# Kernel tuning notes

Hardware: AMD Instinct MI355X
Metric: run time of the kernel (lower is better)

## Reference

```python
"""One inference step of a 4-layer hybrid autoregressive decoder trunk with parallel head groups.

Each layer is a single sandwich-normed mixer sub-layer:
  h = RMSNorm_pre(x);  z = h @ w_in  (one combined input projection), columns split into
    dilated sliding-window attention group: q, k, v (8 heads x 128) + SiLU gate (1024)
    Conformer convolution group: GLU value/gate pair (512 each) + SiLU gate (512)
    memory cross-attention group: q (4 heads x 128) + SiLU gate (512); k/v from mem
  each branch output is multiplied by SiLU(its gate), the three are concatenated (2048)
  and mapped by one output projection;  x <- x + RMSNorm_post(out).

Inputs:
  x_prompt (BATCH, SEQ, D_MODEL), x_sample (DEC_BATCH, DEC_SEQ, D_MODEL),
  mem_prompt (BATCH, N_MEM, D_MODEL),
  cache_attn_k, cache_attn_v (DEPTH, DEC_BATCH, min(WIN, PAST_LEN), N_ATT_HEADS, HEAD_DIM)
      last window rows of keys / values (positions PAST_LEN-L .. PAST_LEN-1),
  state_conv (DEPTH, DEC_BATCH, CONV_K-1, CONV_CH)  last GLU outputs fed to the depthwise conv,
  cache_mem_k, cache_mem_v (DEPTH, DEC_BATCH, N_MEM, N_X_HEADS, HEAD_DIM)  memory keys / values,
  then the weights.
Returns the tuple
  (y_prompt (BATCH, SEQ, D_MODEL),
   y_sample (DEC_BATCH, DEC_SEQ, D_MODEL),
   attn_k_prompt, attn_v_prompt (DEPTH, BATCH, min(WIN, SEQ), N_ATT_HEADS, HEAD_DIM),
   conv_prompt (DEPTH, BATCH, CONV_K-1, CONV_CH),
   mem_k_prompt, mem_v_prompt (DEPTH, BATCH, N_MEM, N_X_HEADS, HEAD_DIM),
   attn_k_sample, attn_v_sample (DEPTH, DEC_BATCH, min(WIN, PAST_LEN), N_ATT_HEADS, HEAD_DIM),
   conv_sample (DEPTH, DEC_BATCH, CONV_K-1, CONV_CH)).
"""
import numpy as np
import jax
import jax.numpy as jnp
from jax import lax

D_MODEL = 2048
BATCH = 2
SEQ = 4096
DEPTH = 4
DEC_BATCH = 8
DEC_SEQ = 8
PAST_LEN = 16384

N_MEM = 256
HEAD_DIM = 128
ATT_W = D_MODEL // 2
N_ATT_HEADS = ATT_W // HEAD_DIM
DIL_PATTERNS = ((128, 1), (512, 4), (2048, 16))
WIN = max(w for w, _ in DIL_PATTERNS)
N_BUCKETS = 32
MAX_DIST = WIN
CONV_CH = D_MODEL // 4
CONV_K = 31
X_W = D_MODEL // 4
N_X_HEADS = X_W // HEAD_DIM
MIX_W = ATT_W + CONV_CH + X_W
IN_SIZES = (ATT_W, ATT_W, ATT_W, ATT_W, CONV_CH, CONV_CH, CONV_CH, X_W, X_W)
IN_W = sum(IN_SIZES)
SPLIT_AT = tuple(int(s) for s in np.cumsum(IN_SIZES)[:-1])
Q_BLOCK = 128
EPS = 1e-6
NEG = -1e30
SCALE = HEAD_DIM ** -0.5


def t5_bucket(dist):
    dist = np.asarray(dist)
    max_exact = N_BUCKETS // 2
    large = max_exact + (np.log(np.maximum(dist, 1) / max_exact)
                         / np.log(MAX_DIST / max_exact) * (N_BUCKETS - max_exact)).astype(np.int32)
    large = np.minimum(large, N_BUCKETS - 1)
    return np.where(dist < max_exact, dist, large).astype(np.int32)


def rms_norm(x, g):
    xf = x.astype(jnp.float32)
    y = xf * lax.rsqrt(jnp.mean(xf * xf, axis=-1, keepdims=True) + EPS)
    return (y * g.astype(jnp.float32)).astype(x.dtype)


def layer_norm(x, g, b):
    xf = x.astype(jnp.float32)
    mu = jnp.mean(xf, axis=-1, keepdims=True)
    var = jnp.mean(jnp.square(xf - mu), axis=-1, keepdims=True)
    y = (xf - mu) * lax.rsqrt(var + EPS) * g.astype(jnp.float32) + b.astype(jnp.float32)
    return y.astype(x.dtype)


def heads(t, n):
    return t.reshape(t.shape[:-1] + (n, HEAD_DIM))


def dilated_attention(q, k_src, v_src, base, lo, rel_bias):
    """q: (B,Q,H,Dh); k_src/v_src: (B,L,H,Dh); base: (Q,) index of each query's own row in k_src;
    rows with index < lo do not exist. For each (window, dilation) pattern the query reads the
    rows at distances 0, d, 2d, ..., window (gathered by stride); the pattern outputs are merged
    with weights proportional to their softmax denominators."""
    outs, lses = [], []
    for w, d in DIL_PATTERNS:
        offs = np.arange(w // d + 1) * d
        bias = rel_bias[t5_bucket(offs)].T.astype(jnp.float32)
        idx = base[:, None] - offs[None, :]
        valid = idx >= lo
        idx = jnp.maximum(idx, 0)
        kg = jnp.take(k_src, idx, axis=1)
        vg = jnp.take(v_src, idx, axis=1)
        logits = jnp.einsum('bqhd,bqjhd->bqhj', q, kg,
                            preferred_element_type=jnp.float32) * SCALE + bias
        logits = jnp.where(valid[None, :, None, :], logits, NEG)
        m = jnp.max(logits, axis=-1, keepdims=True)
        p = jnp.exp(logits - m)
        s = jnp.sum(p, axis=-1, keepdims=True)
        outs.append(jnp.einsum('bqhj,bqjhd->bqhd', p, vg.astype(jnp.float32)) / s)
        lses.append((m + jnp.log(s))[..., 0])
    wts = jax.nn.softmax(jnp.stack(lses, axis=0), axis=0)
    o = sum(wts[i][..., None] * outs[i] for i in range(len(DIL_PATTERNS)))
    return o.astype(q.dtype)


def dilated_attention_prompt(q, k, v, rel_bias):
    B, S, H, Dh = q.shape
    pad = jnp.zeros((B, WIN, H, Dh), k.dtype)
    kp = jnp.concatenate([pad, k], axis=1)
    vp = jnp.concatenate([pad, v], axis=1)
    base = WIN + jnp.arange(Q_BLOCK)

    def block(b):
        q0 = b * Q_BLOCK
        qb = lax.dynamic_slice_in_dim(q, q0, Q_BLOCK, axis=1)
        ks = lax.dynamic_slice_in_dim(kp, q0, WIN + Q_BLOCK, axis=1)
        vs = lax.dynamic_slice_in_dim(vp, q0, WIN + Q_BLOCK, axis=1)
        return dilated_attention(qb, ks, vs, base, WIN - q0, rel_bias)

    out = lax.map(block, jnp.arange(S // Q_BLOCK))
    return out.transpose(1, 0, 2, 3, 4).reshape(B, S, H, Dh)


def dilated_attention_sample(q, k_new, v_new, k_buf, v_buf, rel_bias):
    L = k_buf.shape[1]
    k_src = jnp.concatenate([k_buf, k_new], axis=1)
    v_src = jnp.concatenate([v_buf, v_new], axis=1)
    base = L + jnp.arange(q.shape[1])
    o = dilated_attention(q, k_src, v_src, base, 0, rel_bias)
    return o, k_src[:, -L:], v_src[:, -L:]


def causal_dwconv(u_ext, w, b):
    y = lax.conv_general_dilated(u_ext, w[:, None, :].astype(u_ext.dtype), window_strides=(1,),
                                 padding='VALID', dimension_numbers=('NWC', 'WIO', 'NWC'),
                                 feature_group_count=u_ext.shape[-1])
    return y + b


def conv_tail(c, g, b, w_pw2):
    return jax.nn.silu(layer_norm(c, g, b)) @ w_pw2


def cross_attention(q, mk, mv):
    logits = jnp.einsum('bthd,bmhd->bhtm', q, mk, preferred_element_type=jnp.float32) * SCALE
    p = jax.nn.softmax(logits, axis=-1)
    o = jnp.einsum('bhtm,bmhd->bthd', p, mv.astype(jnp.float32))
    return o.astype(q.dtype)


def mix_out(x, a, c, m, gate_att, gate_conv, gate_mem, w_out, g_post):
    y = jnp.concatenate([a * jax.nn.silu(gate_att), c * jax.nn.silu(gate_conv),
                         m * jax.nn.silu(gate_mem)], axis=-1) @ w_out
    return x + rms_norm(y, g_post)


def setup_inputs(seed: int = 0) -> dict:
    key = jax.random.key(seed)
    ks = jax.random.split(key, 20)
    n = jax.random.normal
    l_buf = min(WIN, PAST_LEN)
    return {
        'x_prompt': n(ks[0], (BATCH, SEQ, D_MODEL), jnp.float32),
        'x_sample': n(ks[1], (DEC_BATCH, DEC_SEQ, D_MODEL), jnp.float32),
        'mem_prompt': n(ks[2], (BATCH, N_MEM, D_MODEL), jnp.float32),
        'cache_attn_k': n(ks[3], (DEPTH, DEC_BATCH, l_buf, N_ATT_HEADS, HEAD_DIM), jnp.float32),
        'cache_attn_v': n(ks[4], (DEPTH, DEC_BATCH, l_buf, N_ATT_HEADS, HEAD_DIM), jnp.float32),
        'state_conv': 0.5 * n(ks[5], (DEPTH, DEC_BATCH, CONV_K - 1, CONV_CH), jnp.float32),
        'cache_mem_k': n(ks[6], (DEPTH, DEC_BATCH, N_MEM, N_X_HEADS, HEAD_DIM), jnp.float32),
        'cache_mem_v': n(ks[7], (DEPTH, DEC_BATCH, N_MEM, N_X_HEADS, HEAD_DIM), jnp.float32),
        'rel_bias': 0.1 * n(ks[8], (N_BUCKETS, N_ATT_HEADS), jnp.float32),
        'norm_pre_g': 1.0 + 0.02 * n(ks[9], (DEPTH, D_MODEL), jnp.float32),
        'w_in': n(ks[10], (DEPTH, D_MODEL, IN_W), jnp.float32) * D_MODEL ** -0.5,
        'w_dw': n(ks[11], (DEPTH, CONV_K, CONV_CH), jnp.float32) * CONV_K ** -0.5,
        'b_dw': 0.01 * n(ks[12], (DEPTH, CONV_CH), jnp.float32),
        'ln_conv_g': 1.0 + 0.02 * n(ks[13], (DEPTH, CONV_CH), jnp.float32),
        'ln_conv_b': 0.02 * n(ks[14], (DEPTH, CONV_CH), jnp.float32),
        'w_pw2': n(ks[15], (DEPTH, CONV_CH, CONV_CH), jnp.float32) * CONV_CH ** -0.5,
        'w_mem_kv': n(ks[16], (DEPTH, D_MODEL, 2 * X_W), jnp.float32) * D_MODEL ** -0.5,
        'w_out': n(ks[17], (DEPTH, MIX_W, D_MODEL), jnp.float32) * MIX_W ** -0.5,
        'norm_post_g': 1.0 + 0.02 * n(ks[18], (DEPTH, D_MODEL), jnp.float32),
    }


def reference(x_prompt, x_sample, mem_prompt, cache_attn_k, cache_attn_v, state_conv,
              cache_mem_k, cache_mem_v, rel_bias, norm_pre_g, w_in, w_dw, b_dw,
              ln_conv_g, ln_conv_b, w_pw2, w_mem_kv, w_out, norm_post_g):
    xp, xs = x_prompt, x_sample
    bp, s_len, _ = xp.shape
    bs, t_len, _ = xs.shape
    l_prompt = min(WIN, s_len)
    akp, avp, cvp, mkp, mvp, aks, avs, cvs = [], [], [], [], [], [], [], []
    for li in range(DEPTH):
        qa, ka, va, ga, uv, ug, gc, qm, gm = jnp.split(
            rms_norm(xp, norm_pre_g[li]) @ w_in[li], SPLIT_AT, axis=-1)
        qa, ka, va = heads(qa, N_ATT_HEADS), heads(ka, N_ATT_HEADS), heads(va, N_ATT_HEADS)
        a = dilated_attention_prompt(qa, ka, va, rel_bias).reshape(bp, s_len, ATT_W)
        u = uv * jax.nn.sigmoid(ug)
        u_ext = jnp.concatenate([jnp.zeros((bp, CONV_K - 1, CONV_CH), u.dtype), u], axis=1)
        c = conv_tail(causal_dwconv(u_ext, w_dw[li], b_dw[li]), ln_conv_g[li], ln_conv_b[li], w_pw2[li])
        mk, mv = jnp.split(mem_prompt @ w_mem_kv[li], 2, axis=-1)
        mk, mv = heads(mk, N_X_HEADS), heads(mv, N_X_HEADS)
        m = cross_attention(heads(qm, N_X_HEADS), mk, mv).reshape(bp, s_len, X_W)
        akp.append(ka[:, -l_prompt:])
        avp.append(va[:, -l_prompt:])
        cvp.append(u_ext[:, -(CONV_K - 1):])
        mkp.append(mk)
        mvp.append(mv)
        xp = mix_out(xp, a, c, m, ga, gc, gm, w_out[li], norm_post_g[li])

        qa, ka, va, ga, uv, ug, gc, qm, gm = jnp.split(
            rms_norm(xs, norm_pre_g[li]) @ w_in[li], SPLIT_AT, axis=-1)
        qa, ka, va = heads(qa, N_ATT_HEADS), heads(ka, N_ATT_HEADS), heads(va, N_ATT_HEADS)
        a, k_buf, v_buf = dilated_attention_sample(qa, ka, va, cache_attn_k[li], cache_attn_v[li], rel_bias)
        a = a.reshape(bs, t_len, ATT_W)
        u = uv * jax.nn.sigmoid(ug)
        u_ext = jnp.concatenate([state_conv[li].astype(u.dtype), u], axis=1)
        c = conv_tail(causal_dwconv(u_ext, w_dw[li], b_dw[li]), ln_conv_g[li], ln_conv_b[li], w_pw2[li])
        m = cross_attention(heads(qm, N_X_HEADS), cache_mem_k[li], cache_mem_v[li]).reshape(bs, t_len, X_W)
        aks.append(k_buf)
        avs.append(v_buf)
        cvs.append(u_ext[:, -(CONV_K - 1):])
        xs = mix_out(xs, a, c, m, ga, gc, gm, w_out[li], norm_post_g[li])

    return (xp, xs, jnp.stack(akp), jnp.stack(avp), jnp.stack(cvp), jnp.stack(mkp), jnp.stack(mvp),
            jnp.stack(aks), jnp.stack(avs), jnp.stack(cvs))
```

## Files before the change

kernel.hip:

```cpp
#include <hip/hip_runtime.h>
#include <hip/hip_cooperative_groups.h>
#include <cstdio>
#include <cstdint>
namespace cg = cooperative_groups;

constexpr int DM = 2048, BATCH = 2, SEQ = 4096, DEPTH = 4, DB = 8, DS = 8;
constexpr int NMEM = 256, HD = 128, ATT_W = 1024, NH = 8, WIN = 2048;
constexpr int CCH = 512, CK = 31, XW = 512, NXH = 4, MIXW = 2048, INW = 6656;
constexpr int MP = BATCH * SEQ;
constexpr int MS = DB * DS;
constexpr int MT = MP + MS;
constexpr int MPAD = 8448;
constexpr float EPS = 1e-6f;
constexpr float SCALE = 0.08838834764831845f, LOG2E = 1.4426950408889634f, QS = SCALE * LOG2E;
constexpr int NT = 512;
constexpr int LDS_BYTES = 155648;

__device__ const unsigned char BUCKET[3][129] = {
 {0,1,2,3,4,5,6,7,8,9,10,11,12,13,14,15,16,16,16,16,16,16,17,17,17,17,17,17,17,17,18,18,18,18,18,18,18,18,18,18,19,19,19,19,19,19,19,19,19,19,19,19,19,19,20,20,20,20,20,20,20,20,20,20,20,20,20,20,20,20,20,20,20,21,21,21,21,21,21,21,21,21,21,21,21,21,21,21,21,21,21,21,21,21,21,21,21,21,21,22,22,22,22,22,22,22,22,22,22,22,22,22,22,22,22,22,22,22,22,22,22,22,22,22,22,22,22,22,22},
 {0,4,8,12,16,16,17,17,18,18,19,19,19,19,20,20,20,20,20,21,21,21,21,21,21,22,22,22,22,22,22,22,22,22,23,23,23,23,23,23,23,23,23,23,23,23,24,24,24,24,24,24,24,24,24,24,24,24,24,24,24,24,25,25,25,25,25,25,25,25,25,25,25,25,25,25,25,25,25,25,25,25,25,26,26,26,26,26,26,26,26,26,26,26,26,26,26,26,26,26,26,26,26,26,26,26,26,26,26,26,26,26,26,27,27,27,27,27,27,27,27,27,27,27,27,27,27,27,27},
 {0,16,18,19,20,21,21,22,22,23,23,23,24,24,24,24,25,25,25,25,25,26,26,26,26,26,26,26,26,27,27,27,27,27,27,27,27,27,27,28,28,28,28,28,28,28,28,28,28,28,28,28,29,29,29,29,29,29,29,29,29,29,29,29,29,29,29,29,29,29,30,30,30,30,30,30,30,30,30,30,30,30,30,30,30,30,30,30,30,30,30,30,30,30,30,31,31,31,31,31,31,31,31,31,31,31,31,31,31,31,31,31,31,31,31,31,31,31,31,31,31,31,31,31,31,31,31,31,31}};

typedef unsigned short bf16_t;
typedef unsigned v4u __attribute__((ext_vector_type(4)));
// ... 291 lines not shown
    for (int i = 0; i < 32; ++i) wv[i] = __builtin_nontemporal_load(W + (size_t)(k0 + 2 * i + (lane >> 5)) * N + n0 + (lane & 31));
#pragma unroll
    for (int i = 0; i < 32; ++i) { const int kk = 2 * i + (lane >> 5); float v = wv[i]; if (g) v *= g[k0 + kk]; scr[kk * 33 + (lane & 31)] = v; }
    asm volatile("s_waitcnt lgkmcnt(0)" ::: "memory");
    const int c = lane & 7;
#pragma unroll
    for (int j = 0; j < 4; ++j) { const int n = (lane >> 3) + 8 * j; const float* s = scr + (8 * c) * 33 + n;
        v4u o; o.x = pk2(s[0 * 33], s[1 * 33]); o.y = pk2(s[2 * 33], s[3 * 33]); o.z = pk2(s[4 * 33], s[5 * 33]); o.w = pk2(s[6 * 33], s[7 * 33]);
        *(v4u*)(WT + (size_t)(d0 + n) * K + k0 + 8 * c) = o; }
    asm volatile("s_waitcnt lgkmcnt(0)" ::: "memory");
}

constexpr int I_IN = (DM / 64) * (INW / 32), I_OUT = (MIXW / 64) * (DM / 32), I_PW = (CCH / 64) * (CCH / 32), I_MKV = (DM / 64) * (1024 / 32);
constexpr int W_ITEMS = I_IN + I_OUT + I_PW;
constexpr size_t CH4 = (size_t)(WIN - DS) * 1024 / 4;
constexpr int C_ITEMS = (int)((size_t)DEPTH * DB * CH4 / 1024);
static_assert((size_t)C_ITEMS * 1024 == (size_t)DEPTH * DB * CH4, "cache shift items");
__device__ __forceinline__ void w_item(int L, int r, float* scr, int lane) {
  if (r < I_IN) { transpose_item(KIN(I_WIN) + (size_t)L * DM * INW, KIN(I_GPRE) + L * DM, DM, INW, WIN_L(L), scr, r, lane, true); return; } r -= I_IN;
  if (r < I_OUT) { transpose_item(KIN(I_WOUT) + (size_t)L * MIXW * DM, nullptr, MIXW, DM, WSP(bf16_t, W_WOUT) + (size_t)L * DM * MIXW, scr, r, lane, false); return; } r -= I_OUT;
  transpose_item(KIN(I_WPW) + (size_t)L * CCH * CCH, nullptr, CCH, CCH, WSP(bf16_t, W_WPW) + (size_t)L * CCH * CCH, scr, r, lane, false);
}
__device__ __forceinline__ void c_item(int q, int lane) {
  const f4* ck = (const f4*)KIN(I_CK); const f4* cv = (const f4*)KIN(I_CV); f4* ok = (f4*)(KOUT() + O_AKS); f4* ov = (f4*)(KOUT() + O_AVS);
  const size_t i0 = (size_t)q * 1024; const size_t lb = i0 / CH4, r0 = i0 % CH4;
  const size_t so = lb * ((size_t)WIN * 256) + DS * 256 + r0 + lane, dof = lb * ((size_t)WIN * 256) + r0 + lane;
  f4 a[8], b[8];
#pragma unroll
  for (int h = 0; h < 2; ++h) {
#pragma unroll
    for (int j = 0; j < 8; ++j) { a[j] = __builtin_nontemporal_load(ck + so + (h * 8 + j) * 64); b[j] = __builtin_nontemporal_load(cv + so + (h * 8 + j) * 64); }
#pragma unroll
    for (int j = 0; j < 8; ++j) { __builtin_nontemporal_store(a[j], ok + dof + (h * 8 + j) * 64); __builtin_nontemporal_store(b[j], ov + dof + (h * 8 + j) * 64); } }
}
static_assert(CH4 % 1024 == 0, "cache shift item size");
constexpr int NSLOT_W = 3312;
__device__ __forceinline__ void ph_filler(int li, int vs0, int nv, int nvs, float* lds_f, int wave_s) {
  OPAQUE_IDS
  const int lane = tid_ & 63; float* scr = lds_f + wave_s * (64 * 33);
  constexpr int CQ = C_ITEMS / DEPTH;
  for (int v = vs0; v < vs0 + nv; ++v) {
    if (li + 1 < DEPTH) for (int r = v; r < W_ITEMS; r += nvs) w_item(li + 1, r, scr, lane);
#ifndef COPY_IN_PROLOGUE
    for (int q = v; q < CQ; q += nvs) c_item(li * CQ + q, lane);
#endif
  }
}
static_assert(C_ITEMS % DEPTH == 0, "cache shift quarter");

__device__ __forceinline__ void ph_prologue(float* lds_f, int wave_s) {
  OPAQUE_IDS
  const int lane = tid_ & 63, wave = tid_ >> 6;
  float* scr = lds_f + wave * (64 * 33);
  for (int it = GW; it < W_ITEMS + DEPTH * I_MKV; it += NGW) {
    if (it < W_ITEMS) w_item(0, it, scr, lane);
    else { const int r = it - W_ITEMS, L = r / I_MKV; transpose_item(KIN(I_WMKV) + (size_t)L * DM * 1024, nullptr, DM, 1024, WSP(bf16_t, W_WMKV) + (size_t)L * 1024 * DM, scr, r % I_MKV, lane, false); }
  }
#ifdef COPY_IN_PROLOGUE
  for (int q = GW; q < C_ITEMS; q += NGW) c_item(q, lane);
#endif
  { const float* mem_prompt = KIN(I_MEM); bf16_t* memb = WSP(bf16_t, W_MEMB);
    for (size_t i = GT; i < (size_t)512 * DM; i += NGT) memb[i] = (bf16_t)f2bf(mem_prompt[i]); }
  {
    const f4* ck = (const f4*)KIN(I_CMK); const f4* cv = (const f4*)KIN(I_CMV); unsigned long long* ok = WSP(unsigned long long, W_CMKB); unsigned long long* ov = WSP(unsigned long long, W_CMVB);
    for (size_t i = GT; i < (size_t)DEPTH * DB * NMEM * 512 / 4; i += NGT) { const f4 a = ck[i], b = cv[i];
      ok[i] = (unsigned long long)pk2(a[0], a[1]) | ((unsigned long long)pk2(a[2], a[3]) << 32); ov[i] = (unsigned long long)pk2(b[0], b[1]) | ((unsigned long long)pk2(b[2], b[3]) << 32); } }
  {
    const float* xp = KIN(I_XP); const float* xs = KIN(I_XS); bf16_t* xa = WSP(bf16_t, W_XA);
    for (int w = MT + GW; w < MPAD; w += NGW) { unsigned long long* o = (unsigned long long*)(xa + (size_t)w * DM); for (int j = 0; j < 8; ++j) o[lane + 64 * j] = 0ull; }
#define PR_XR(w) ((const f4*)(((w) < MP) ? xp + (size_t)(w) * DM : xs + (size_t)((w) - MP) * DM))
    int w = GW;
    if (w < MT) {
      f4 v[8];
#pragma unroll
      for (int j = 0; j < 8; ++j) v[j] = PR_XR(w)[lane + 64 * j];
      for (;;) {
        const int wn = w + NGW; const bool more = wn < MT; f4 vn[8];
        if (more) {
#pragma unroll
          for (int j = 0; j < 8; ++j) vn[j] = PR_XR(wn)[lane + 64 * j]; }
        float s = 0.f;
#pragma unroll
        for (int j = 0; j < 8; ++j) s += (v[j][0] * v[j][0] + v[j][1] * v[j][1]) + (v[j][2] * v[j][2] + v[j][3] * v[j][3]);
        const float rstd = rsqrtf(wave_sum(s) / DM + EPS); unsigned long long* o = (unsigned long long*)(xa + (size_t)w * DM);
#pragma unroll
        for (int j = 0; j < 8; ++j) o[lane + 64 * j] = (unsigned long long)pk2(v[j][0] * rstd, v[j][1] * rstd) | ((unsigned long long)pk2(v[j][2] * rstd, v[j][3] * rstd) << 32);
        if (!more) break;
        w = wn;
#pragma unroll
        for (int j = 0; j < 8; ++j) v[j] = vn[j];
      }
    }
#undef PR_XR
  }
  {
    const float* st = KIN(I_ST); float* o = KOUT() + O_CVS;
    for (size_t i = GT; i < (size_t)DEPTH * DB * 22 * CCH; i += NGT) { const size_t lb = i / (22 * CCH), r = i % (22 * CCH); o[lb * 30 * CCH + r] = st[lb * 30 * CCH + 8 * CCH + r]; } }
}

namespace att {
using bf16x8 = __attribute__((ext_vector_type(8))) short;
using s16x4  = __attribute__((ext_vector_type(4))) short;
using f32x16 = __attribute__((ext_vector_type(16))) float;
using u32x4  = __attribute__((ext_vector_type(4))) unsigned;
using f32x8  = __attribute__((ext_vector_type(8))) float;
constexpr int TBL_N = 192, TBL_O = 32, LDS_TBL = 131072, LDS_WSF = LDS_TBL + 3 * NH * TBL_N * 4;
static_assert(LDS_WSF + 8 * 128 * 4 <= LDS_MISC && LDS_MISC + 64 <= LDS_BYTES, "attention LDS map");
constexpr float THR = 4.f;
#define KSWZ(row, colB) ((row) * 256 + ((colB) ^ (((row) & 7) << 4)))
#define SBAR() __builtin_amdgcn_sched_barrier(0)
__device__ __forceinline__ int crow(int r, int hi) { return (r & 3) + 8 * (r >> 2) + 4 * hi; }
__device__ __forceinline__ unsigned cvtpk(float lo, float hi) { unsigned r; asm volatile("v_cvt_pk_bf16_f32 %0, %1, %2" : "=v"(r) : "v"(lo), "v"(hi)); return r; }
__device__ __forceinline__ int v_st(int k, int c) { const int kk = (k & ~0xC) | ((k & 4) << 1) | ((k & 8) >> 1); return ((kk >> 3) * 4 + (c >> 5)) * 512 + ((kk & 7) * 32 + (c & 31)) * 2; }
__device__ __forceinline__ int v_rd_base(int lane) { return ((lane & 3) << 3) | (((lane >> 2) & 3) << 6) | (((lane >> 4) & 1) << 5) | (((lane >> 5) & 1) << 8); }
constexpr int v_rd_off(int d0, int ks, int half) { return d0 * 512 + ks * 4096 + half * 2048; }
template <int OFF> __device__ __forceinline__ s16x4 tr_read(int vb) { s16x4 r; asm volatile("ds_read_b64_tr_b16 %0, %1 offset:%2" : "=&v"(r) : "v"(vb), "i"(OFF) : "memory"); return r; }
template <int D0> __device__ __forceinline__ void pv_one(f32x16& od, int vb, bf16x8 pa0, bf16x8 pa1) {
  const s16x4 l0 = tr_read<v_rd_off(D0, 0, 0)>(vb), h0 = tr_read<v_rd_off(D0, 0, 1)>(vb), l1 = tr_read<v_rd_off(D0, 1, 0)>(vb), h1 = tr_read<v_rd_off(D0, 1, 1)>(vb);
  asm volatile("s_waitcnt lgkmcnt(0)" ::: "memory"); SBAR();
#define PK(L, H) (bf16x8){L[0], L[1], L[2], L[3], H[0], H[1], H[2], H[3]}
  od = __builtin_amdgcn_mfma_f32_32x32x16_bf16(pa0, PK(l0, h0), od, 0, 0, 0);
  od = __builtin_amdgcn_mfma_f32_32x32x16_bf16(pa1, PK(l1, h1), od, 0, 0, 0);
#undef PK
}
__device__ __forceinline__ bf16x8 tobf(f32x8 x) { u32x4 w = {cvtpk(x[0], x[1]), cvtpk(x[2], x[3]), cvtpk(x[4], x[5]), cvtpk(x[6], x[7])}; return __builtin_bit_cast(bf16x8, w); }

struct Task {
  int row0, rstep, head;
  const bf16_t *Kb, *Vb;
  const float *Kc, *Vc, *Kn, *Vn;
  int q0, t0, pat, pend, nrows, rs;
};
template <bool SAMPLE, bool CROSS, int OUT>
__device__ __forceinline__ void wave_task(char* lds, int wave, int lane_in, const Task& T) {
  int lane = lane_in; asm volatile("" : "+v"(lane));
  const int r32 = lane & 31, hi = lane >> 5, rsub = lane >> 4, ch = lane & 15;
  char* Kl = lds + wave * 16384; char* Vl = Kl + 8192;
  float* wsf = (float*)(lds + LDS_WSF) + wave * 128;
  const int vb = (int)(unsigned)(uintptr_t)Vl + v_rd_base(lane);
  bf16x8 qr[8];
  { const bf16_t* Q0 = CROSS ? WSP(bf16_t, W_QMB) + (size_t)T.row0 * 512 + T.head * HD : WSP(bf16_t, W_QB) + (size_t)T.row0 * 1024 + T.head * HD; const int qstride = T.rstep * (CROSS ? 512 : 1024);
#pragma unroll
    for (int d0 = 0; d0 < 8; ++d0) qr[d0] = *(const bf16x8*)(Q0 + r32 * qstride + d0 * 16 + hi * 8); }
  float m_reg = -1e30f, l_reg = 0.f; f32x16 o[4] = {};
  const int RS = CROSS ? 1024 : T.rs;
  bf16x8 kst[8], vst[8];
  const int loff = rsub * RS + ch * 16;
#define LOAD_T(t) do { const char* kp_ = (const char*)T.Kb + (size_t)(t) * (32 * RS) + loff; const char* vp_ = (const char*)T.Vb + (size_t)(t) * (32 * RS) + loff; \
    _Pragma("unroll") for (int c = 0; c < 8; ++c) { kst[c] = *(const bf16x8*)(kp_ + c * 4 * RS); vst[c] = *(const bf16x8*)(vp_ + c * 4 * RS); } } while (0)
#define WRITE_T() do { _Pragma("unroll") for (int c = 0; c < 8; ++c) { *(bf16x8*)(Kl + KSWZ(4 * c + rsub, ch * 16)) = kst[c]; *(bf16x8*)(Vl + v_st(4 * c + rsub, ch * 8)) = vst[c]; } } while (0)
#define DIRECT_TILE(d, t) do { _Pragma("unroll") for (int c = 0; c < 8; ++c) { const int row = 4 * c + rsub; int pos = T.q0 + (32 * (t) + row - 128) * (d); pos = pos < 0 ? 0 : (pos > WIN + DS - 1 ? WIN + DS - 1 : pos); \
      const float* kr = (CROSS || pos < WIN) ? T.Kc + (size_t)pos * (CROSS ? 512 : 1024) : T.Kn + (size_t)(pos - DS) * 1024; const float* vr = (CROSS || pos < WIN) ? T.Vc + (size_t)pos * (CROSS ? 512 : 1024) : T.Vn + (size_t)(pos - DS) * 1024; \
      const f32x8 kf = *(const f32x8*)(kr + ch * 8), vf = *(const f32x8*)(vr + ch * 8); *(bf16x8*)(Kl + KSWZ(row, ch * 16)) = tobf(kf); *(bf16x8*)(Vl + v_st(row, ch * 8)) = tobf(vf); if ((c & 3) == 3) SBAR(); } } while (0)
  constexpr int NTL = CROSS ? NMEM / 32 : 5;
  int pi = T.pat, t = SAMPLE ? 0 : T.t0;
  if constexpr (!SAMPLE) LOAD_T(t);
  for (;;) {
    if constexpr (!SAMPLE) WRITE_T();
    else { if constexpr (CROSS) { const int q0s = 128; (void)q0s; }
           const int d = CROSS ? 1 : (pi == 0 ? 1 : pi == 1 ? 4 : 16); DIRECT_TILE(d, t); }
    int pin = pi, tn = t + 1;
    if (tn >= NTL) { tn = 0; pin = pi + 1; }
    const bool more = (SAMPLE && !CROSS) ? (pin < T.pend) : (tn != 0);
    if constexpr (!SAMPLE) { if (more) LOAD_T(tn); }
    f32x16 p0 = {};
#pragma unroll
    for (int d0 = 0; d0 < 8; ++d0) { const bf16x8 a = *(const bf16x8*)(Kl + KSWZ(r32, (d0 * 16 + hi * 8) * 2)); p0 = __builtin_amdgcn_mfma_f32_32x32x16_bf16(a, qr[d0], p0, 0, 0, 0); }
    if constexpr (!CROSS) { const float* tp = (const float*)(lds + LDS_TBL) + (pi * NH + T.head) * TBL_N + TBL_O + 32 * t + 4 * hi - (SAMPLE ? 0 : r32);
#pragma unroll
// ... 95 lines not shown
  for (int tk = t_lo + slot; tk < t_hi; tk += nslots) {
    att::Task T{}; T.rstep = 1; T.t0 = 0; T.pat = 0; T.q0 = 128;
    if (tk < NTASK_P) {
      const int h = tk & 3, rt = tk >> 2, b = rt >> 7; const size_t kvo = ((size_t)li * 512 + b * NMEM) * 512 + h * HD;
      T.row0 = rt * 32; T.head = h; T.Kb = WSP(bf16_t, W_MKB) + kvo; T.Vb = WSP(bf16_t, W_MVB) + kvo; T.nrows = 32;
      att::wave_task<false, true, 0>(lds, wave, lane, T);
    } else {
      const int h = (tk - NTASK_P) & 3, b = (tk - NTASK_P) >> 2; const size_t kvo = ((size_t)(li * DB + b) * NMEM) * 512 + h * HD;
      T.row0 = MP + b * DS; T.head = h; T.Kb = WSP(bf16_t, W_CMKB) + kvo; T.Vb = WSP(bf16_t, W_CMVB) + kvo; T.nrows = DS;
      att::wave_task<false, true, 0>(lds, wave, lane, T);
    }
  }
}
__device__ __forceinline__ void ph_attn1(int li, char* lds, int wave_s) {
  OPAQUE_IDS
  const int lane = tid_ & 63, wave = wave_s;
  { const int x = bid_ & 7, j = (bid_ >> 3) * 8 + wave;
    for (int jj = j; jj < 256; jj += (nb_ >> 3) * 8) { const int bh = 2 * x + (jj >> 7), qt = jj & 127;
      { att::Task T = prompt_task(0, bh >> 3, bh & 7, 0, qt * 32); att::wave_task<false, false, 1>(lds, wave, lane, T); }
      { att::Task T = prompt_task(1, bh >> 3, bh & 7, qt >> 5, (qt & 31) * 32); att::wave_task<false, false, 1>(lds, wave, lane, T); } } }
  if (wave < 4) { for (int tk = bid_ * 4 + wave; tk < 2 * DB * NH * DS; tk += nb_ * 4) { const int pat = tk & 1, q = tk >> 1;
      att::Task T = sample_task(li, q >> 6, (q >> 3) & 7, q & 7, pat, pat + 1); att::wave_task<true, false, 1>(lds, wave, lane, T); } }
  else cross_tasks(li, lds, wave, lane, 0, (MP / 32) * NXH, bid_ * 4 + (wave - 4), nb_ * 4);
}
__device__ __forceinline__ void ph_attn2(int li, char* lds, int wave_s) {
  OPAQUE_IDS
  const int lane = tid_ & 63, wave = wave_s;
  const int x = bid_ & 7, j = (bid_ >> 3) * 8 + wave;
  for (int jj = j; jj < 256; jj += (nb_ >> 3) * 8) { const int bh = 2 * x + (jj >> 7), r16 = (jj >> 3) & 15, it = jj & 7;
    att::Task T = prompt_task(2, bh >> 3, bh & 7, r16, it * 32);
    att::wave_task<false, false, 2>(lds, wave, lane, T); }
  { const int vb_ = (bid_ + nb_ - 66 % nb_) % nb_;
    for (int q = vb_ * 8 + wave; q < DB * NH * DS; q += nb_ * 8) { att::Task T = sample_task(li, q >> 6, (q >> 3) & 7, q & 7, 2, 3); att::wave_task<true, false, 2>(lds, wave, lane, T); } }
  { const int vb2 = (bid_ + nb_ - 130 % nb_) % nb_;
    if (wave == 0) cross_tasks(li, lds, wave, lane, (MP / 32) * NXH, (MP / 32) * NXH + DB * NXH, vb2, nb_); }
}
__device__ __forceinline__ void ph_conv_tiles(int li, char* lds, int wave_s) {
  OPAQUE_IDS
  const int c = tid_, lane = tid_ & 63, wave = tid_ >> 6;
  const float* u = WSP(float, W_U); const float* state = KIN(I_ST) + (size_t)li * DB * 30 * CCH; const float* wdw = KIN(I_WDW) + (size_t)li * CK * CCH;
  const float* lg = KIN(I_LNG) + li * CCH; const float* lb = KIN(I_LNB) + li * CCH; bf16_t* cact = WSP(bf16_t, W_CACT);
  float* tile = (float*)lds;
  for (int tl = bid_; tl < MP / 32 + DB; tl += nb_) {
    const bool samp = tl >= MP / 32;
    const int ntok = samp ? DS : 32;
    float win[62];
    if (!samp) { const int t0 = (tl * 32) & (SEQ - 1); const float* ub = u + (size_t)(tl * 32 - 30) * CCH + c;
#pragma unroll
      for (int k = 0; k < 62; ++k) win[k] = (t0 - 30 + k >= 0) ? ub[(size_t)k * CCH] : 0.f; }
    else { const int b = tl - MP / 32; const float* sb = state + (size_t)b * 30 * CCH + c; const float* ub = u + (size_t)(MP + b * DS) * CCH + c;
#pragma unroll
      for (int k = 0; k < 62; ++k) win[k] = (k < 30) ? sb[(size_t)k * CCH] : (k < 30 + DS ? ub[(size_t)(k - 30) * CCH] : 0.f); }
    float w[CK];
#pragma unroll
    for (int k = 0; k < CK; ++k) w[k] = wdw[k * CCH + c];
    const float bias = KIN(I_BDW)[li * CCH + c];
    __syncthreads();
#pragma unroll
    for (int t = 0; t < 32; ++t) { if (t < ntok) { float a = bias;
#pragma unroll
      for (int k = 0; k < CK; ++k) a += w[k] * win[t + k];
      tile[t * CCH + c] = a; } }
    __syncthreads();
#pragma unroll
    for (int j = 0; j < 4; ++j) { const int t = wave * 4 + j;
      if (t < ntok) {
        const f4 v0 = *(const f4*)(tile + t * CCH + lane * 8), v1 = *(const f4*)(tile + t * CCH + lane * 8 + 4);
        const float mean = wave_sum((v0[0] + v0[1]) + (v0[2] + v0[3]) + (v1[0] + v1[1]) + (v1[2] + v1[3])) * (1.f / CCH);
        const f4 d0 = v0 - mean, d1 = v1 - mean;
        const float rstd = rsqrtf(wave_sum((d0[0] * d0[0] + d0[1] * d0[1]) + (d0[2] * d0[2] + d0[3] * d0[3]) + (d1[0] * d1[0] + d1[1] * d1[1]) + (d1[2] * d1[2] + d1[3] * d1[3])) * (1.f / CCH) + EPS);
        const f4 g0 = *(const f4*)(lg + lane * 8), g1 = *(const f4*)(lg + lane * 8 + 4), b0 = *(const f4*)(lb + lane * 8), b1 = *(const f4*)(lb + lane * 8 + 4);
        const f4 y0 = d0 * rstd * g0 + b0, y1 = d1 * rstd * g1 + b1;
        v4u o; o.x = pk2(silu(y0[0]), silu(y0[1])); o.y = pk2(silu(y0[2]), silu(y0[3])); o.z = pk2(silu(y1[0]), silu(y1[1])); o.w = pk2(silu(y1[2]), silu(y1[3]));
        const size_t row = samp ? (size_t)MP + (tl - MP / 32) * DS + t : (size_t)tl * 32 + t;
        *(v4u*)(cact + row * CCH + lane * 8) = o; } }
  }
  __syncthreads();
}

__device__ __forceinline__ void ph_postpre(int li, int wave_s) {
  OPAQUE_IDS
  const int lane = tid_ & 63;
  const bf16_t* y = WSP(bf16_t, W_Y); const float* ysq = WSP(float, W_YSQ);
  float* xcur = WSP(float, W_XCUR); bf16_t* xa = WSP(bf16_t, W_XA); float* out = KOUT(); const float* xp = KIN(I_XP); const float* xs = KIN(I_XS);
  f4 gv[8];
  { const f4* g = (const f4*)(KIN(I_GPOST) + li * DM);
#pragma unroll
    for (int j = 0; j < 8; ++j) gv[j] = g[lane + 64 * j]; }
#define PP_XR(w) ((const f4*)((li == 0) ? (((w) < MP) ? xp + (size_t)(w) * DM : xs + (size_t)((w) - MP) * DM) : xcur + (size_t)(w) * DM))
#define PP_LOAD(w, X, Y, Q) do { const f4* xr_ = PP_XR(w); const unsigned long long* yr_ = (const unsigned long long*)(y + (size_t)(w) * DM); Q = ysq[(size_t)(w) * 32 + (lane & 31)]; \
    _Pragma("unroll") for (int j = 0; j < 8; ++j) { X[j] = xr_[lane + 64 * j]; Y[j] = yr_[lane + 64 * j]; } } while (0)
  int w = GW; if (w >= MT) return;
  f4 xv[8]; unsigned long long yv[8]; float q;
  PP_LOAD(w, xv, yv, q);
  for (;;) {
    const int wn = w + NGW; const bool more = wn < MT;
    f4 xn[8]; unsigned long long yn[8]; float qn = 0.f;
    if (more) PP_LOAD(wn, xn, yn, qn);
    const float rstd_y = rsqrtf(wave_sum(q) * 0.5f / DM + EPS);
    f4* xo = (f4*)((li == DEPTH - 1) ? ((w < MP) ? out + O_YP + (size_t)w * DM : out + O_YS + (size_t)(w - MP) * DM) : xcur + (size_t)w * DM);
    f4 v[8]; float s = 0.f;
#pragma unroll
    for (int j = 0; j < 8; ++j) { const unsigned long long yw = yv[j]; const f4 yf = {bflo((unsigned)yw), bfhi((unsigned)yw), bflo((unsigned)(yw >> 32)), bfhi((unsigned)(yw >> 32))};
      v[j] = xv[j] + yf * rstd_y * gv[j]; xo[lane + 64 * j] = v[j];
      s += (v[j][0] * v[j][0] + v[j][1] * v[j][1]) + (v[j][2] * v[j][2] + v[j][3] * v[j][3]); }
    if (li < DEPTH - 1) {
      const float rstd = rsqrtf(wave_sum(s) / DM + EPS); unsigned long long* o = (unsigned long long*)(xa + (size_t)w * DM);
#pragma unroll
      for (int j = 0; j < 8; ++j) o[lane + 64 * j] = (unsigned long long)pk2(v[j][0] * rstd, v[j][1] * rstd) | ((unsigned long long)pk2(v[j][2] * rstd, v[j][3] * rstd) << 32);
    }
    if (!more) break;
    w = wn; q = qn;
#pragma unroll
    for (int j = 0; j < 8; ++j) { xv[j] = xn[j]; yv[j] = yn[j]; }
  }
#undef PP_LOAD
#undef PP_XR
}

#define XB_TMO      128
#define XB_XCNT(j)  (256  + 64 * (j))
#define XB_XSUB(j)  (1280 + 64 * (j))
#define XB_XGEN(j)  (2304 + 64 * (j))
#define XB_TOP      3328
#define XB_TOPGEN   3392
#define XCD_BAR_WORDS 3456
#define XB_SPIN_CAP (1u << 20)
__device__ __forceinline__ unsigned xb_ld(unsigned* p)              { return __hip_atomic_load(p, __ATOMIC_RELAXED, __HIP_MEMORY_SCOPE_AGENT); }
__device__ __forceinline__ unsigned xb_add(unsigned* p, unsigned v) { return __hip_atomic_fetch_add(p, v, __ATOMIC_RELAXED, __HIP_MEMORY_SCOPE_AGENT); }
__device__ __forceinline__ unsigned xb_xcc_id() { return (unsigned)__builtin_amdgcn_s_getreg((3 << 11) | 20) & 0xFu; }
#define XB_SPIN(cond, bar) do { unsigned _sp = 0; while (cond) { __builtin_amdgcn_s_sleep(1); \
    if ((++_sp & 255u) == 0u) { if (xb_ld(&(bar)[XB_TMO])) break; if (_sp > XB_SPIN_CAP) { atomicAdd(&(bar)[XB_TMO], 1u); break; } } } } while (0)
__device__ __forceinline__ void xcd_barrier_post(unsigned* bar, int wave_s) { if (wave_s == 0 && lane_id_v() == 0) (void)xb_add(&bar[XB_XCNT(xb_xcc_id())], 1u); }
__device__ __forceinline__ void xcd_barrier_complete(unsigned* bar, unsigned x, unsigned G, unsigned& nloc, unsigned& nx) {
    unsigned sum, cnt, mine, sp = 0u;
    for (;;) {
        sum = 0u; cnt = 0u; mine = 0u;
#pragma unroll
        for (unsigned j = 0; j < 16; ++j) { const unsigned c = xb_ld(&bar[XB_XCNT(j)]); sum += c; cnt += (c > 0u) ? 1u : 0u; mine = (j == x) ? c : mine; }
        if (sum == G) break;
        __builtin_amdgcn_s_sleep(1);
        if ((++sp & 255u) == 0u) { if (xb_ld(&bar[XB_TMO])) break; if (sp > XB_SPIN_CAP) { atomicAdd(&bar[XB_TMO], 1u); break; } }
    }
    nloc = mine > 0u ? mine : 1u; nx = cnt > 0u ? cnt : 1u;
}
__device__ __forceinline__ void xcd_barrier(unsigned* bar, volatile LAS unsigned* st, int wave_s) {
    asm volatile("s_waitcnt vmcnt(0)" ::: "memory");
    __syncthreads();
    if (wave_s == 0 && lane_id_v() == 0) {
        __builtin_amdgcn_s_waitcnt(0);
        const unsigned x = xb_xcc_id();
        unsigned nloc = st[0], nx = st[1];
        if (nloc == 0u) { xcd_barrier_complete(bar, x, gridDim.x, nloc, nx); st[0] = nloc; st[1] = nx; }
        const unsigned old = xb_add(&bar[XB_XSUB(x)], 1u);
        const unsigned gen = old / nloc;
        if (old + 1u == (gen + 1u) * nloc) {
            __builtin_amdgcn_fence(__ATOMIC_RELEASE, "agent");
            asm volatile("s_waitcnt vmcnt(0)" ::: "memory");
            const unsigned og = xb_add(&bar[XB_TOP], 1u);
            const unsigned tg = og / nx;
            if (og + 1u == (tg + 1u) * nx) xb_add(&bar[XB_TOPGEN], 1u);
            else XB_SPIN(xb_ld(&bar[XB_TOPGEN]) == tg, bar);
            __builtin_amdgcn_fence(__ATOMIC_ACQUIRE, "agent");
            xb_add(&bar[XB_XGEN(x)], 1u);
            asm volatile("s_waitcnt vmcnt(0)" ::: "memory");
        } else {
            XB_SPIN(xb_ld(&bar[XB_XGEN(x)]) == gen, bar);
            __builtin_amdgcn_fence(__ATOMIC_ACQUIRE, "agent");
            asm volatile("s_waitcnt vmcnt(0)" ::: "memory");
        }
    }
    __syncthreads();
}

__global__ void __launch_bounds__(NT, 2) fwd_mega(Params p) {
  extern __shared__ __attribute__((aligned(16))) unsigned char lds[];
  cg::grid_group grid = cg::this_grid();
  PG8_LAS unsigned char* lds3 = (PG8_LAS unsigned char*)lds;
  const int wave_s = __builtin_amdgcn_readfirstlane(threadIdx.x >> 6);
  volatile LAS unsigned* bst = (volatile LAS unsigned*)((LAS unsigned char*)lds + LDS_MISC);
  if (threadIdx.x < 2) bst[threadIdx.x] = 0u;
  build_bias_tables((char*)lds, wave_s);
  ph_prologue((float*)lds, wave_s);
  if (KWS() == nullptr) grid.sync();
  xcd_barrier_post(WSP(unsigned, W_BAR), wave_s);
  xcd_barrier(WSP(unsigned, W_BAR), bst, wave_s);
#ifndef PROBE_SUB
#define PROBE_SUB -99
#endif
#pragma unroll 1
  for (int ph = 0; ph < DEPTH * 5; ++ph) {
    const int li = ph / 5, sub = ph % 5 + 1;
#pragma unroll 1
    for (int rep = 0; rep < ((sub == PROBE_SUB && (sub != 5 || li == 0 || li == DEPTH - 1)) ? 2 : 1); ++rep) {
    if (sub == 1 || sub == 3 || sub == 4) {
      pg8::Gemm g; pg8::EpiMulti E; int extra = 0;
      if (sub == 1) { g = pg8::Gemm{WSP(bf16_t, W_XA), WIN_L(li), MPAD, INW, DM}; E = pg8::EpiMulti{1, li}; extra = (li == 0) ? 32 : 0; }
      else if (sub == 3) { g = pg8::Gemm{WSP(bf16_t, W_CACT), WSP(bf16_t, W_WPW) + (size_t)li * CCH * CCH, MPAD, CCH, CCH}; E = pg8::EpiMulti{3, li}; }
      else { g = pg8::Gemm{WSP(bf16_t, W_MIX), WSP(bf16_t, W_WOUT) + (size_t)li * DM * MIXW, MPAD, DM, MIXW}; E = pg8::EpiMulti{2, li}; }
      int bid_ = blockIdx.x; asm volatile("" : "+s"(bid_)); int nb_ = gridDim.x; asm volatile("" : "+s"(nb_));
// ... 39 lines not shown
```

Before: 2.159 ms.

## Store residual stream in bf16 and double-buffer post/pre-norm row loads

The residual stream between layers (xcur) is now stored as bf16 instead of fp32. The prologue writes the initial bf16 copy, and the post-norm phase reads and writes bf16, which halves the residual traffic per layer. The row loop is also restructured to keep two rows of loads in flight (A/B double buffering) with a permuted column mapping so each lane handles contiguous 8-element chunks. This trades residual accuracy, since rounding to bf16 now accumulates across layers, for less memory bandwidth in a bandwidth-bound phase.

```diff
diff --git a/kernel.hip b/kernel.hip
--- a/kernel.hip
+++ b/kernel.hip
@@ -397,9 +397,10 @@
         float s = 0.f;
 #pragma unroll
         for (int j = 0; j < 8; ++j) s += (v[j][0] * v[j][0] + v[j][1] * v[j][1]) + (v[j][2] * v[j][2] + v[j][3] * v[j][3]);
-        const float rstd = rsqrtf(wave_sum(s) / DM + EPS); unsigned long long* o = (unsigned long long*)(xa + (size_t)w * DM);
-#pragma unroll
-        for (int j = 0; j < 8; ++j) o[lane + 64 * j] = (unsigned long long)pk2(v[j][0] * rstd, v[j][1] * rstd) | ((unsigned long long)pk2(v[j][2] * rstd, v[j][3] * rstd) << 32);
+        const float rstd = rsqrtf(wave_sum(s) / DM + EPS); unsigned long long* o = (unsigned long long*)(xa + (size_t)w * DM); unsigned long long* xr0 = (unsigned long long*)(WSP(bf16_t, W_XCUR) + (size_t)w * DM);
+#pragma unroll
+        for (int j = 0; j < 8; ++j) { o[lane + 64 * j] = (unsigned long long)pk2(v[j][0] * rstd, v[j][1] * rstd) | ((unsigned long long)pk2(v[j][2] * rstd, v[j][3] * rstd) << 32);
+          xr0[lane + 64 * j] = (unsigned long long)pk2(v[j][0], v[j][1]) | ((unsigned long long)pk2(v[j][2], v[j][3]) << 32); }
         if (!more) break;
         w = wn;
 #pragma unroll
@@ -661,40 +662,43 @@
   OPAQUE_IDS
   const int lane = tid_ & 63;
   const bf16_t* y = WSP(bf16_t, W_Y); const float* ysq = WSP(float, W_YSQ);
-  float* xcur = WSP(float, W_XCUR); bf16_t* xa = WSP(bf16_t, W_XA); float* out = KOUT(); const float* xp = KIN(I_XP); const float* xs = KIN(I_XS);
+  bf16_t* xcur = WSP(bf16_t, W_XCUR); bf16_t* xa = WSP(bf16_t, W_XA); float* out = KOUT(); const float* xp = KIN(I_XP); const float* xs = KIN(I_XS);
   f4 gv[8];
   { const f4* g = (const f4*)(KIN(I_GPOST) + li * DM);
 #pragma unroll
-    for (int j = 0; j < 8; ++j) gv[j] = g[lane + 64 * j]; }
-#define PP_XR(w) ((const f4*)((li == 0) ? (((w) < MP) ? xp + (size_t)(w) * DM : xs + (size_t)((w) - MP) * DM) : xcur + (size_t)(w) * DM))
-#define PP_LOAD(w, X, Y, Q) do { const f4* xr_ = PP_XR(w); const unsigned long long* yr_ = (const unsigned long long*)(y + (size_t)(w) * DM); Q = ysq[(size_t)(w) * 32 + (lane & 31)]; \
-    _Pragma("unroll") for (int j = 0; j < 8; ++j) { X[j] = xr_[lane + 64 * j]; Y[j] = yr_[lane + 64 * j]; } } while (0)
+    for (int p = 0; p < 4; ++p) { gv[2 * p] = g[128 * p + 2 * lane]; gv[2 * p + 1] = g[128 * p + 2 * lane + 1]; } }
+#define PP_LOAD(ROW_, XB, Y, Q) do { const v4u* yr_ = (const v4u*)(y + (size_t)(ROW_) * DM); const v4u* xr_ = (const v4u*)(xcur + (size_t)(ROW_) * DM); Q = ysq[(size_t)(ROW_) * 32 + (lane & 31)]; \
+    _Pragma("unroll") for (int p = 0; p < 4; ++p) { XB[p] = xr_[64 * p + lane]; Y[p] = yr_[64 * p + lane]; } } while (0)
+#define UNLO(W) ((f4){bflo((W).x), bfhi((W).x), bflo((W).y), bfhi((W).y)})
+#define UNHI(W) ((f4){bflo((W).z), bfhi((W).z), bflo((W).w), bfhi((W).w)})
+#define PP_PROC(ROW_, XB, Y, Q) do { \
+    const float rstd_y = rsqrtf(wave_sum(Q) * 0.5f / DM + EPS); f4 v[8]; float s = 0.f; \
+    _Pragma("unroll") for (int p = 0; p < 4; ++p) { const f4 x0 = UNLO(XB[p]), x1 = UNHI(XB[p]); \
+      v[2 * p] = x0 + UNLO(Y[p]) * rstd_y * gv[2 * p]; v[2 * p + 1] = x1 + UNHI(Y[p]) * rstd_y * gv[2 * p + 1]; } \
+    _Pragma("unroll") for (int j = 0; j < 8; ++j) s += (v[j][0] * v[j][0] + v[j][1] * v[j][1]) + (v[j][2] * v[j][2] + v[j][3] * v[j][3]); \
+    if (li == DEPTH - 1) { f4* xo = (f4*)(((ROW_) < MP) ? out + O_YP + (size_t)(ROW_) * DM : out + O_YS + (size_t)((ROW_) - MP) * DM); \
+      _Pragma("unroll") for (int p = 0; p < 4; ++p) { xo[128 * p + 2 * lane] = v[2 * p]; xo[128 * p + 2 * lane + 1] = v[2 * p + 1]; } \
+    } else { const float rstd = rsqrtf(wave_sum(s) / DM + EPS); v4u* o = (v4u*)(xa + (size_t)(ROW_) * DM); v4u* xo = (v4u*)(xcur + (size_t)(ROW_) * DM); \
+      _Pragma("unroll") for (int p = 0; p < 4; ++p) { const f4 a = v[2 * p], c = v[2 * p + 1]; v4u wx, wa; \
+        wx.x = pk2(a[0], a[1]); wx.y = pk2(a[2], a[3]); wx.z = pk2(c[0], c[1]); wx.w = pk2(c[2], c[3]); \
+        wa.x = pk2(a[0] * rstd, a[1] * rstd); wa.y = pk2(a[2] * rstd, a[3] * rstd); wa.z = pk2(c[0] * rstd, c[1] * rstd); wa.w = pk2(c[2] * rstd, c[3] * rstd); \
+        xo[64 * p + lane] = wx; o[64 * p + lane] = wa; } } } while (0)
   int w = GW; if (w >= MT) return;
-  f4 xv[8]; unsigned long long yv[8]; float q;
-  PP_LOAD(w, xv, yv, q);
+  v4u xbA[4], yvA[4], xbB[4], yvB[4]; float qA, qB = 0.f;
+  PP_LOAD(w, xbA, yvA, qA);
+  if (w + NGW < MT) PP_LOAD(w + NGW, xbB, yvB, qB);
   for (;;) {
-    const int wn = w + NGW; const bool more = wn < MT;
-    f4 xn[8]; unsigned long long yn[8]; float qn = 0.f;
-    if (more) PP_LOAD(wn, xn, yn, qn);
-    const float rstd_y = rsqrtf(wave_sum(q) * 0.5f / DM + EPS);
-    f4* xo = (f4*)((li == DEPTH - 1) ? ((w < MP) ? out + O_YP + (size_t)w * DM : out + O_YS + (size_t)(w - MP) * DM) : xcur + (size_t)w * DM);
-    f4 v[8]; float s = 0.f;
-#pragma unroll
-    for (int j = 0; j < 8; ++j) { const unsigned long long yw = yv[j]; const f4 yf = {bflo((unsigned)yw), bfhi((unsigned)yw), bflo((unsigned)(yw >> 32)), bfhi((unsigned)(yw >> 32))};
-      v[j] = xv[j] + yf * rstd_y * gv[j]; xo[lane + 64 * j] = v[j];
-      s += (v[j][0] * v[j][0] + v[j][1] * v[j][1]) + (v[j][2] * v[j][2] + v[j][3] * v[j][3]); }
-    if (li < DEPTH - 1) {
-      const float rstd = rsqrtf(wave_sum(s) / DM + EPS); unsigned long long* o = (unsigned long long*)(xa + (size_t)w * DM);
-#pragma unroll
-      for (int j = 0; j < 8; ++j) o[lane + 64 * j] = (unsigned long long)pk2(v[j][0] * rstd, v[j][1] * rstd) | ((unsigned long long)pk2(v[j][2] * rstd, v[j][3] * rstd) << 32);
-    }
-    if (!more) break;
-    w = wn; q = qn;
-#pragma unroll
-    for (int j = 0; j < 8; ++j) { xv[j] = xn[j]; yv[j] = yn[j]; }
+    PP_PROC(w, xbA, yvA, qA);
+    if (w + 2 * NGW < MT) PP_LOAD(w + 2 * NGW, xbA, yvA, qA);
+    if (w + NGW >= MT) break;
+    PP_PROC(w + NGW, xbB, yvB, qB);
+    if (w + 3 * NGW < MT) PP_LOAD(w + 3 * NGW, xbB, yvB, qB);
+    w += 2 * NGW; if (w >= MT) break;
   }
+#undef PP_PROC
 #undef PP_LOAD
-#undef PP_XR
+#undef UNLO
+#undef UNHI
 }
 
 #define XB_TMO      128
```

Result: no change. 2.159 ms (-0.0%).
